# Performance work log

Measured on AMD Instinct MI355X. Metric: run time of the kernel, lower is better.

Reference implementation:

```python
"""Two-layer hybrid decoder trunk: parallel gated branches (Griffin-style merge) of a
causal multi-scale pooling mixer (PoolFormer-style) and causal stick-breaking attention,
each branch widened with a SiLU gate path (Mamba-block style), pre-RMSNorm, residual adds,
final RMSNorm.

Inputs:
  x           (BATCH, SEQ, D_MODEL)               residual stream
  norm_g      (DEPTH, D_MODEL)                    pre-mixer RMSNorm gains
  w_in        (DEPTH, D_MODEL, IN_WIDTH)          single combined input projection
  b_gate      (DEPTH, 2 * D_MODEL)                biases of the two per-channel branch gates
  pool_w      (DEPTH, N_POOL_GROUPS, POOL_GROUP, POOL_GROUP)  per-group linear maps
  pool_scale  (DEPTH, POOL_WIDTH)                 per-channel scale of the pooling mixer
  w_pool_up   (DEPTH, POOL_WIDTH, D_MODEL)        pooling branch -> D_MODEL
  w_attn_up   (DEPTH, ATTN_WIDTH, D_MODEL)        attention branch -> D_MODEL
  w_out       (DEPTH, D_MODEL, D_MODEL)           output projection after the gated merge
  final_g     (D_MODEL,)                          final RMSNorm gain
Output:
  (BATCH, SEQ, D_MODEL)
"""
import jax, jax.numpy as jnp
from jax import lax
import numpy as np

D_MODEL = 1024
BATCH = 4
SEQ = 8192
DEPTH = 2

POOL_WIDTH = D_MODEL // 2
POOL_WINDOWS = (2, 4, 8, 16)
N_POOL_GROUPS = len(POOL_WINDOWS)
POOL_GROUP = POOL_WIDTH // N_POOL_GROUPS
N_HEADS = 8
HEAD_DIM = 64
ATTN_WIDTH = N_HEADS * HEAD_DIM
Q_BLOCK = 128
IN_WIDTH = 2 * POOL_WIDTH + 4 * ATTN_WIDTH + 2 * D_MODEL
RMS_EPS = 1e-6


def rms_norm(x, g):
    xf = x.astype(jnp.float32)
    y = xf * lax.rsqrt(jnp.mean(xf * xf, axis=-1, keepdims=True) + RMS_EPS)
    return (y * g.astype(jnp.float32)).astype(x.dtype)


def multiscale_pool(u, w_group, scale):
    """u: (B, S, POOL_WIDTH). Group g takes the trailing causal mean over POOL_WINDOWS[g]
    positions (available positions only near the start) minus the token itself, then a
    per-group linear map and a per-channel scale."""
    B, S, _ = u.shape
    grp = u.astype(jnp.float32).reshape(B, S, N_POOL_GROUPS, POOL_GROUP)
    cs = jnp.cumsum(grp, axis=1)
    pos = jnp.arange(S)
    means = []
    for g, w in enumerate(POOL_WINDOWS):
        c = cs[:, :, g]
        prev = jnp.pad(c, ((0, 0), (w, 0), (0, 0)))[:, :S]
        cnt = jnp.minimum(pos + 1, w).astype(jnp.float32)[None, :, None]
        means.append((c - prev) / cnt)
    pooled = jnp.stack(means, axis=2) - grp
    mixed = jnp.einsum('bsgc,gcd->bsgd', pooled, w_group.astype(jnp.float32))
    return (mixed.reshape(B, S, POOL_WIDTH) * scale.astype(jnp.float32)).astype(u.dtype)


def stick_breaking_attention(q, k, v):
    """q, k, v: (B, S, H, Dh). A[t,s] = beta[t,s] * prod_{s<j<t} (1 - beta[t,j]),
    beta = sigmoid(q.k / sqrt(Dh)), strictly causal (s < t), no softmax, no positions.
    Swept over blocks of Q_BLOCK queries."""
    B, S, H, Dh = q.shape
    n_blocks = S // Q_BLOCK
    qb = q.reshape(B, n_blocks, Q_BLOCK, H, Dh).transpose(1, 0, 2, 3, 4)
    kf = k.astype(jnp.float32)
    vf = v.astype(jnp.float32)
    key_pos = jnp.arange(S)
    inv_sqrt_d = 1.0 / float(np.sqrt(Dh))

    def one_block(args):
        q_blk, blk = args
        logits = jnp.einsum('bqhd,bkhd->bhqk', q_blk.astype(jnp.float32), kf) * inv_sqrt_d
        q_pos = blk * Q_BLOCK + jnp.arange(Q_BLOCK)
        mask = (key_pos[None, :] < q_pos[:, None])[None, None]
        log_beta = jax.nn.log_sigmoid(logits)
        log_1m_beta = jnp.where(mask, jax.nn.log_sigmoid(-logits), 0.0)
        later = lax.cumsum(log_1m_beta, axis=3, reverse=True) - log_1m_beta
        wts = jnp.where(mask, jnp.exp(log_beta + later), 0.0)
        return jnp.einsum('bhqk,bkhd->bqhd', wts, vf)

    out = lax.map(one_block, (qb, jnp.arange(n_blocks)))
    return out.transpose(1, 0, 2, 3, 4).reshape(B, S, H, Dh).astype(q.dtype)


def setup_inputs(seed: int = 0) -> dict:
    key = jax.random.key(seed)
    ks = jax.random.split(key, 11)
    f32 = jnp.float32
    x = jax.random.normal(ks[0], (BATCH, SEQ, D_MODEL), f32)
    norm_g = 1.0 + 0.05 * jax.random.normal(ks[1], (DEPTH, D_MODEL), f32)
    w_in = jax.random.normal(ks[2], (DEPTH, D_MODEL, IN_WIDTH), f32) * D_MODEL ** -0.5
    b_gate = 0.01 * jax.random.normal(ks[3], (DEPTH, 2 * D_MODEL), f32)
    pool_w = jax.random.normal(ks[4], (DEPTH, N_POOL_GROUPS, POOL_GROUP, POOL_GROUP), f32) * POOL_GROUP ** -0.5
    pool_scale = 1.0 + 0.1 * jax.random.normal(ks[5], (DEPTH, POOL_WIDTH), f32)
    w_pool_up = jax.random.normal(ks[6], (DEPTH, POOL_WIDTH, D_MODEL), f32) * POOL_WIDTH ** -0.5
    w_attn_up = jax.random.normal(ks[7], (DEPTH, ATTN_WIDTH, D_MODEL), f32) * ATTN_WIDTH ** -0.5
    w_out = jax.random.normal(ks[8], (DEPTH, D_MODEL, D_MODEL), f32) * D_MODEL ** -0.5
    final_g = 1.0 + 0.05 * jax.random.normal(ks[9], (D_MODEL,), f32)
    return {"x": x, "norm_g": norm_g, "w_in": w_in, "b_gate": b_gate, "pool_w": pool_w,
            "pool_scale": pool_scale, "w_pool_up": w_pool_up, "w_attn_up": w_attn_up,
            "w_out": w_out, "final_g": final_g}


def reference(x, norm_g, w_in, b_gate, pool_w, pool_scale, w_pool_up, w_attn_up, w_out, final_g):
    B, S, D = x.shape
    splits = np.cumsum([POOL_WIDTH, POOL_WIDTH, ATTN_WIDTH, ATTN_WIDTH, ATTN_WIDTH, ATTN_WIDTH]).tolist()
    for l in range(DEPTH):
        h = rms_norm(x, norm_g[l])
        proj = jnp.einsum('bsd,de->bse', h, w_in[l])
        u_pool, z_pool, q, k, v, z_attn, gate_logits = jnp.split(proj, splits, axis=-1)
        y_pool = multiscale_pool(u_pool, pool_w[l], pool_scale[l]) * jax.nn.silu(z_pool)
        attn = stick_breaking_attention(q.reshape(B, S, N_HEADS, HEAD_DIM),
                                        k.reshape(B, S, N_HEADS, HEAD_DIM),
                                        v.reshape(B, S, N_HEADS, HEAD_DIM))
        y_attn = attn.reshape(B, S, ATTN_WIDTH) * jax.nn.silu(z_attn)
        gates = jax.nn.sigmoid(gate_logits + b_gate[l]).reshape(B, S, 2, D)
        merged = (gates[:, :, 0] * jnp.einsum('bsp,pd->bsd', y_pool, w_pool_up[l])
                  + gates[:, :, 1] * jnp.einsum('bsa,ad->bsd', y_attn, w_attn_up[l]))
        x = x + jnp.einsum('bsd,de->bse', merged, w_out[l])
    return rms_norm(x, final_g)
```

## Files before the change

### kernel.hip

```cpp
#include <hip/hip_runtime.h>
#include <hip/hip_cooperative_groups.h>
#include <cstdio>
#include <cstdint>
namespace cg = cooperative_groups;
namespace pg8 {
#define PG8_LAS __attribute__((address_space(3)))
typedef unsigned short bf16_t;
typedef short bf16x8 __attribute__((ext_vector_type(8)));
typedef float f32x4 __attribute__((ext_vector_type(4)));
typedef unsigned u32x4 __attribute__((ext_vector_type(4)));
constexpr int BM = 256, BK = 64, HALF = 128, HTB = HALF * BK * 2  , STAGE_BYTES = 8 * HTB, NXCD = 8, WGM = 8;

__host__ __device__ __forceinline__ int lds_byte(int r, int c) { const int st = (r >> 4) * 2 + (c >> 5), rr = r & 15, cc = c & 31, ob = rr * 64 + cc * 2; return st * 1024 + (ob ^ (((ob >> 9) & 1) << 5)); }
__host__ __device__ __forceinline__ void stage_rc(int b, int& R, int& C) { const int st = b / 1024, sb = b % 1024, swz = sb ^ (((sb >> 9) & 1) << 5); R = (st >> 1) * 16 + swz / 64; C = (st & 1) * 32 + (swz % 64) / 2; }
__host__ __device__ __forceinline__ int perm32(int rho) { const int n = rho >> 4, i = rho & 15; return 8 * (i >> 2) + 4 * n + (i & 3); }

struct Unit { int pm, pn; };
struct Gemm { const bf16_t* A; const bf16_t* Bt; int M, N, K, lda, ldb; };

struct StaticOrder {
    int nM, nN, nwg, G, c;
    __host__ __device__ void init(int M, int N, int G_, int c_) { nM = M / BM; nN = N / BM; nwg = nM * nN; G = G_; c = c_; }
    __host__ __device__ bool next(int i, Unit& u) const {
        const long L = (long)i * G + c; if (L >= nwg) return false;
        int wgid = (int)L; { const int q = nwg / NXCD, r = nwg % NXCD, xcd = wgid % NXCD, off = wgid / NXCD; wgid = (xcd < r ? xcd * (q + 1) : r * (q + 1) + (xcd - r) * q) + off; }
        const int nig = WGM * nN, gid = wgid / nig, fm = gid * WGM, gsz = (nM - fm) < WGM ? (nM - fm) : WGM;
        u.pm = fm + ((wgid % nig) % gsz); u.pn = (wgid % nig) / gsz; return true;
    }
    __device__ __forceinline__ void a_ready(const Unit&) const {}
    __device__ __forceinline__ void done(const Unit&) const {}
};

__device__ __forceinline__ unsigned cvt_pk_bf16(float lo, float hi) { unsigned r; asm volatile("v_cvt_pk_bf16_f32 %0, %1, %2" : "=v"(r) : "v"(lo), "v"(hi)); return r; }
typedef float f32x2 __attribute__((ext_vector_type(2)));
__device__ __forceinline__ float bf_lo(unsigned u) { return __uint_as_float(u << 16); }
__device__ __forceinline__ float bf_hi(unsigned u) { return __uint_as_float(u & 0xffff0000u); }
__device__ __forceinline__ float sigmoid_f(float v) { return __builtin_amdgcn_rcpf(1.0f + __builtin_amdgcn_exp2f(-1.4426950408889634f * v)); }
constexpr float RMS_EPS_F = 1e-6f;
constexpr float QSCALE = 0.125f * 1.4426950408889634f;

struct EpiProj {
    static constexpr bool PERM = true, AFTER_DRAIN = false;
    bf16_t *VP, *ZP, *Q, *K, *V, *ZA, *G; const float* ssp; const float* bgate;
    __device__ __forceinline__ void operator()(const f32x4 (&acc)[2][2][4][2], const Unit& u, int wr, int wc, int fr, int fq) const {
        const int pn = u.pn; bf16_t* base; int ld, mode, colt; float sc = 1.f;
        if (pn < 12) { const int seg = pn >> 1; colt = (pn & 1) * 256; ld = 512;
            base = seg == 0 ? VP : seg == 1 ? ZP : seg == 2 ? Q : seg == 3 ? K : seg == 4 ? V : ZA;
            mode = (seg == 1 || seg == 5) ? 1 : 0; if (seg == 2) sc = QSCALE; }
        else { base = G; colt = (pn - 12) * 256; ld = 2048; mode = 2; }
        const int row0 = u.pm * BM + wr * 64 + fr, col0 = colt + wc * 32 + 8 * fq;
        f32x4 bv[2][2];
#pragma unroll
        for (int bj = 0; bj < 2; ++bj)
#pragma unroll
            for (int n = 0; n < 2; ++n) bv[bj][n] = (mode == 2) ? *(const f32x4*)(bgate + col0 + bj * HALF + 4 * n) : (f32x4){0.f, 0.f, 0.f, 0.f};
#pragma unroll
        for (int ai = 0; ai < 2; ++ai)
#pragma unroll
            for (int m = 0; m < 4; ++m) { const int row = row0 + ai * HALF + m * 16;
                const f32x4 st = *((const f32x4*)(ssp + (size_t)row * 16) + fq);
                float ss = (st[0] + st[1]) + (st[2] + st[3]); ss += __shfl_xor(ss, 16); ss += __shfl_xor(ss, 32);
                const float rstd = __builtin_amdgcn_rsqf(ss * (1.0f / 1024.0f) + RMS_EPS_F) * sc;
                bf16_t* rowp = base + (size_t)row * ld + col0;
#pragma unroll
                for (int bj = 0; bj < 2; ++bj) { f32x4 v0 = acc[ai][bj][m][0] * rstd, v1 = acc[ai][bj][m][1] * rstd;
                    if (mode == 2) { v0 = v0 + bv[bj][0]; v1 = v1 + bv[bj][1];
#pragma unroll
                        for (int e = 0; e < 4; ++e) { v0[e] = sigmoid_f(v0[e]); v1[e] = sigmoid_f(v1[e]); } }
                    else if (mode == 1) {
#pragma unroll
                        for (int e = 0; e < 4; ++e) { v0[e] = v0[e] * sigmoid_f(v0[e]); v1[e] = v1[e] * sigmoid_f(v1[e]); } }
                    u32x4 w; w.x = cvt_pk_bf16(v0[0], v0[1]); w.y = cvt_pk_bf16(v0[2], v0[3]); w.z = cvt_pk_bf16(v1[0], v1[1]); w.w = cvt_pk_bf16(v1[2], v1[3]);
                    *(u32x4*)(rowp + bj * HALF) = w; } }
    }
};
template <int PASS> struct EpiMerge {
    static constexpr bool PERM = true, AFTER_DRAIN = false;
    bf16_t* MG; const bf16_t* G;
    __device__ __forceinline__ void operator()(const f32x4 (&acc)[2][2][4][2], const Unit& u, int wr, int wc, int fr, int fq) const {
        const int row0 = u.pm * BM + wr * 64 + fr, col0 = u.pn * BM + wc * 32 + 8 * fq;
#pragma unroll
        for (int ai = 0; ai < 2; ++ai)
#pragma unroll
            for (int m = 0; m < 4; ++m) { const int row = row0 + ai * HALF + m * 16;
#pragma unroll
                for (int bj = 0; bj < 2; ++bj) { const int col = col0 + bj * HALF;
                    const u32x4 gq = *(const u32x4*)(G + (size_t)row * 2048 + PASS * 1024 + col);
                    f32x4 v0 = acc[ai][bj][m][0], v1 = acc[ai][bj][m][1];
                    v0[0] *= bf_lo(gq.x); v0[1] *= bf_hi(gq.x); v0[2] *= bf_lo(gq.y); v0[3] *= bf_hi(gq.y);
                    v1[0] *= bf_lo(gq.z); v1[1] *= bf_hi(gq.z); v1[2] *= bf_lo(gq.w); v1[3] *= bf_hi(gq.w);
                    u32x4* mp = (u32x4*)(MG + (size_t)row * 1024 + col);
                    if (PASS == 1) { const u32x4 pq = *mp;
                        v0[0] += bf_lo(pq.x); v0[1] += bf_hi(pq.x); v0[2] += bf_lo(pq.y); v0[3] += bf_hi(pq.y);
                        v1[0] += bf_lo(pq.z); v1[1] += bf_hi(pq.z); v1[2] += bf_lo(pq.w); v1[3] += bf_hi(pq.w); }
                    u32x4 w; w.x = cvt_pk_bf16(v0[0], v0[1]); w.y = cvt_pk_bf16(v0[2], v0[3]); w.z = cvt_pk_bf16(v1[0], v1[1]); w.w = cvt_pk_bf16(v1[2], v1[3]);
                    *mp = w; } }
    }
};
struct EpiOut {
    static constexpr bool PERM = false, AFTER_DRAIN = false;
    const float* xin; float* xout; bf16_t* XG; const float* gnext; float* ssp; int write_xg;
    __device__ __forceinline__ void operator()(const f32x4 (&acc)[2][2][4][2], const Unit& u, int wr, int wc, int fr, int fq) const {
        typedef unsigned u32x2v __attribute__((ext_vector_type(2)));
        const int col0 = u.pn * BM + wc * 32 + 4 * fq;
#pragma unroll
        for (int ai = 0; ai < 2; ++ai)
#pragma unroll
            for (int m = 0; m < 4; ++m) { const int row = u.pm * BM + ai * HALF + wr * 64 + m * 16 + fr; const size_t off = (size_t)row * 1024 + col0; float ss = 0.f;
#pragma unroll
                for (int bj = 0; bj < 2; ++bj)
#pragma unroll
                    for (int n = 0; n < 2; ++n) { const int co = bj * HALF + n * 16;
                        const f32x4 v = *(const f32x4*)(xin + off + co) + acc[ai][bj][m][n];
                        *(f32x4*)(xout + off + co) = v; ss += (v[0] * v[0] + v[1] * v[1]) + (v[2] * v[2] + v[3] * v[3]);
                        if (write_xg) { const f32x4 gg = *(const f32x4*)(gnext + col0 + co); u32x2v w; w.x = cvt_pk_bf16(v[0] * gg[0], v[1] * gg[1]); w.y = cvt_pk_bf16(v[2] * gg[2], v[3] * gg[3]);
                            *(u32x2v*)(XG + off + co) = w; } }
                ss += __shfl_xor(ss, 16); ss += __shfl_xor(ss, 32);
                if (fq == 0) ssp[(size_t)row * 16 + u.pn * 4 + wc] = ss; }
    }
};
template <class Epi, class Sched, bool ALIGN_EPI = false, bool SP2 = false>
__device__ __forceinline__ void gemm_phase(PG8_LAS unsigned char* lds, const Gemm g_in, const Sched& S, const Epi& E) {
    Gemm g = g_in; asm volatile("" : "+s"(g.A), "+s"(g.Bt));
    int tid_ = threadIdx.x; asm volatile("" : "+v"(tid_));
    const int tid = tid_, wid = __builtin_amdgcn_readfirstlane(tid >> 6), lane = tid & 63, wr = wid >> 2, wc = wid & 3, fr = lane & 15, fq = lane >> 4;
    const int K = g.K, nt = K / BK;
    unsigned voffA[2], voffB[2];
#pragma unroll
    for (int i = 0; i < 2; ++i) { int R, C; stage_rc(tid * 16 + i * 8192, R, C); const int Rb = Epi::PERM ? ((R & ~31) + perm32(R & 31)) : R;
        voffA[i] = (unsigned)(R * g.lda + C) * 2u; voffB[i] = (unsigned)(Rb * g.ldb + C) * 2u; }
    const size_t kstep = (size_t)(BK * 2);
    const size_t hstepA = (size_t)HALF * g.lda * 2, hstepB = (size_t)HALF * g.ldb * 2;
    const size_t tstepA = 2 * hstepA, tstepB = 2 * hstepB;
    const unsigned ldsw = (unsigned)wid * 1024u;
    const int aoff = lds_byte(wr * 64 + fr, fq * 8), boff = lds_byte(wc * 32 + fr, fq * 8);
#define PG8_SA(b, h) (((b) * 2 + (h)) * HTB)
#define PG8_SB(b, h) ((4 + (b) * 2 + (h)) * HTB)
#define PG8_STAGE(bufoff, gbase, voff) do { _Pragma("unroll") for (int _i = 0; _i < 2; ++_i) \
        __builtin_amdgcn_global_load_lds((const unsigned*)((const char*)(gbase) + (voff)[_i]), (PG8_LAS unsigned*)(lds + (bufoff) + ldsw + _i * 8192), 16, 0, 0); } while (0)
#define PG8_LDA(dst, b, h) do { _Pragma("unroll") for (int m = 0; m < 4; ++m) _Pragma("unroll") for (int k = 0; k < 2; ++k) dst[m][k] = *(const PG8_LAS bf16x8*)(lds + PG8_SA(b, h) + aoff + m * 2048 + k * 1024); } while (0)
#define PG8_LDB(dst, b, h) do { _Pragma("unroll") for (int n = 0; n < 2; ++n) _Pragma("unroll") for (int k = 0; k < 2; ++k) dst[n][k] = *(const PG8_LAS bf16x8*)(lds + PG8_SB(b, h) + boff + n * 2048 + k * 1024); } while (0)
#define PG8_MMA(ai, bj, At, Bt) do { __builtin_amdgcn_s_setprio(1); _Pragma("unroll") for (int m = 0; m < 4; ++m) _Pragma("unroll") for (int n = 0; n < 2; ++n) _Pragma("unroll") for (int k = 0; k < 2; ++k) \
        acc[ai][bj][m][n] = __builtin_amdgcn_mfma_f32_16x16x32_bf16(Bt[n][k], At[m][k], acc[ai][bj][m][n], 0, 0, 0); __builtin_amdgcn_s_setprio(0); } while (0)
#define PG8_WAIT_V(n) asm volatile("s_waitcnt vmcnt(" #n ")" ::: "memory")
#define PG8_WAIT_L(n) asm volatile("s_waitcnt lgkmcnt(" #n ")" ::: "memory")
#define PG8_BAR __builtin_amdgcn_s_barrier()
#define PG8_SCHED __builtin_amdgcn_sched_barrier(0)
    Unit cur, nxt; int ui = 0;
    if (!S.next(0, cur)) return;
    f32x4 acc[2][2][4][2];
#pragma unroll
    for (int a = 0; a < 2; ++a)
#pragma unroll
        for (int b = 0; b < 2; ++b)
#pragma unroll
            for (int m = 0; m < 4; ++m)
#pragma unroll
                for (int n = 0; n < 2; ++n) acc[a][b][m][n] = (f32x4){0.f, 0.f, 0.f, 0.f};
    bf16x8 At[4][2], B0[2][2], B1[2][2];
    const char* cA = (const char*)g.A + (size_t)cur.pm * tstepA; const char* cB = (const char*)g.Bt + (size_t)cur.pn * tstepB;
    S.a_ready(cur);
    if constexpr (SP2) {
        PG8_STAGE(PG8_SB(0, 0), cB, voffB); PG8_STAGE(PG8_SB(0, 1), cB + hstepB, voffB); PG8_STAGE(PG8_SA(0, 0), cA, voffA); PG8_STAGE(PG8_SA(0, 1), cA + hstepA, voffA);
        if (wr == 1) PG8_BAR;
        PG8_WAIT_V(2); PG8_BAR;
        PG8_STAGE(PG8_SB(1, 0), cB + kstep, voffB); PG8_STAGE(PG8_SA(1, 0), cA + kstep, voffA); PG8_STAGE(PG8_SB(1, 1), cB + hstepB + kstep, voffB);
        PG8_WAIT_V(6); PG8_BAR;
    } else {
        PG8_STAGE(PG8_SB(0, 0), cB, voffB); PG8_STAGE(PG8_SA(0, 0), cA, voffA); PG8_STAGE(PG8_SB(0, 1), cB + hstepB, voffB); PG8_STAGE(PG8_SA(0, 1), cA + hstepA, voffA);
        if (wr == 1) PG8_BAR;
        PG8_WAIT_V(4); PG8_BAR;
        PG8_STAGE(PG8_SB(1, 0), cB + kstep, voffB); PG8_STAGE(PG8_SA(1, 0), cA + kstep, voffA); PG8_STAGE(PG8_SB(1, 1), cB + hstepB + kstep, voffB);
        PG8_WAIT_V(6); PG8_BAR;
    }
    for (;;) {
        const bool has_next = S.next(ui + 1, nxt);
        const char* nA = has_next ? (const char*)g.A + (size_t)nxt.pm * tstepA : cA; const char* nB = has_next ? (const char*)g.Bt + (size_t)nxt.pn * tstepB : cB;
        for (int t = 0; t < nt; t += 2) {
            const bool last = (t == nt - 2);
            const char* a1 = cA + (size_t)(t + 1) * kstep;
            const char* a2 = last ? nA : cA + (size_t)(t + 2) * kstep; const char* b2 = last ? nB : cB + (size_t)(t + 2) * kstep;
            const char* a3 = a2 + kstep; const char* b3 = b2 + kstep;
            if (last && has_next) S.a_ready(nxt);
            if constexpr (SP2) {
            PG8_LDB(B0, 0, 0); PG8_LDB(B1, 0, 1); PG8_SCHED; PG8_LDA(At, 0, 0); PG8_STAGE(PG8_SA(1, 1), a1 + hstepA, voffA);
            PG8_WAIT_V(8); PG8_WAIT_L(0); PG8_BAR; PG8_MMA(0, 0, At, B0); PG8_MMA(0, 1, At, B1); PG8_BAR; PG8_SCHED;
            PG8_LDA(At, 0, 1); PG8_STAGE(PG8_SB(0, 0), b2, voffB); PG8_STAGE(PG8_SB(0, 1), b2 + hstepB, voffB); PG8_STAGE(PG8_SA(0, 0), a2, voffA);
            PG8_WAIT_V(8); PG8_WAIT_L(0); PG8_BAR; PG8_MMA(1, 0, At, B0); PG8_MMA(1, 1, At, B1); PG8_BAR; PG8_SCHED;
            PG8_LDB(B0, 1, 0); PG8_LDB(B1, 1, 1); PG8_SCHED; PG8_LDA(At, 1, 0); PG8_STAGE(PG8_SA(0, 1), a2 + hstepA, voffA);
            PG8_WAIT_V(8); PG8_WAIT_L(0); PG8_BAR; PG8_MMA(0, 0, At, B0); PG8_MMA(0, 1, At, B1); PG8_BAR; PG8_SCHED;
            PG8_LDA(At, 1, 1); PG8_STAGE(PG8_SB(1, 0), b3, voffB); PG8_STAGE(PG8_SB(1, 1), b3 + hstepB, voffB); PG8_STAGE(PG8_SA(1, 0), a3, voffA);
            PG8_WAIT_V(8); PG8_WAIT_L(0); PG8_BAR; PG8_MMA(1, 0, At, B0); PG8_MMA(1, 1, At, B1); PG8_BAR; PG8_SCHED;
            } else {
            PG8_LDB(B0, 0, 0); PG8_SCHED; PG8_LDA(At, 0, 0); PG8_STAGE(PG8_SA(1, 1), a1 + hstepA, voffA);
            PG8_WAIT_L(8); PG8_BAR; PG8_WAIT_L(0); PG8_MMA(0, 0, At, B0); PG8_BAR; PG8_SCHED;
            PG8_LDB(B1, 0, 1); PG8_STAGE(PG8_SB(0, 0), b2, voffB);
            PG8_BAR; PG8_WAIT_L(0); PG8_MMA(0, 1, At, B1); PG8_BAR;
            PG8_LDA(At, 0, 1); PG8_STAGE(PG8_SA(0, 0), a2, voffA);
            PG8_BAR; PG8_WAIT_L(0); PG8_MMA(1, 0, At, B0); PG8_BAR; PG8_SCHED;
            PG8_STAGE(PG8_SB(0, 1), b2 + hstepB, voffB);
            PG8_WAIT_V(6); PG8_BAR; PG8_MMA(1, 1, At, B1); PG8_BAR;
            PG8_LDB(B0, 1, 0); PG8_SCHED; PG8_LDA(At, 1, 0); PG8_STAGE(PG8_SA(0, 1), a2 + hstepA, voffA);
            PG8_WAIT_L(8); PG8_BAR; PG8_WAIT_L(0); PG8_MMA(0, 0, At, B0); PG8_BAR; PG8_SCHED;
            PG8_LDB(B1, 1, 1); PG8_STAGE(PG8_SB(1, 0), b3, voffB);
            PG8_BAR; PG8_WAIT_L(0); PG8_MMA(0, 1, At, B1); PG8_BAR;
            PG8_LDA(At, 1, 1); PG8_STAGE(PG8_SA(1, 0), a3, voffA);
            PG8_BAR; PG8_WAIT_L(0); PG8_MMA(1, 0, At, B0); PG8_BAR; PG8_SCHED;
            PG8_STAGE(PG8_SB(1, 1), b3 + hstepB, voffB);
            PG8_WAIT_V(6); PG8_BAR; PG8_MMA(1, 1, At, B1); PG8_BAR;
            }
        }
        if constexpr (ALIGN_EPI) { if (wr == 0) PG8_BAR; }
        if constexpr (!Epi::AFTER_DRAIN) { int fr_ = fr, fq_ = fq; asm volatile("" : "+v"(fr_), "+v"(fq_));   E(acc, cur, wr, wc, fr_, fq_); S.done(cur); }
        if (!has_next) break;
#pragma unroll
        for (int a = 0; a < 2; ++a)
#pragma unroll
            for (int b = 0; b < 2; ++b)
#pragma unroll
                for (int m = 0; m < 4; ++m)
#pragma unroll
                    for (int n = 0; n < 2; ++n) acc[a][b][m][n] = (f32x4){0.f, 0.f, 0.f, 0.f};
        cur = nxt; cA = nA; cB = nB; ++ui;
        if constexpr (ALIGN_EPI) { if (wr == 1) PG8_BAR; }
    }
    PG8_WAIT_V(0);
    if constexpr (!ALIGN_EPI) { if (wr == 0) PG8_BAR; }
    PG8_BAR;
    if constexpr (Epi::AFTER_DRAIN) { E.fused(acc, cur, wr, wc, fr, fq, lds, wid, lane); S.done(cur); }
#undef PG8_SA
#undef PG8_SB
#undef PG8_STAGE
#undef PG8_LDA
#undef PG8_LDB
#undef PG8_MMA
#undef PG8_WAIT_V
#undef PG8_WAIT_L
#undef PG8_BAR
#undef PG8_SCHED
}
}
#define LAS __attribute__((address_space(3)))
typedef unsigned short bf16;
typedef unsigned v4u __attribute__((ext_vector_type(4)));
typedef unsigned v2u __attribute__((ext_vector_type(2)));
typedef float f32x4 __attribute__((ext_vector_type(4)));
typedef float f32x16 __attribute__((ext_vector_type(16)));
typedef short bf16x8 __attribute__((ext_vector_type(8)));
typedef short s16x4 __attribute__((ext_vector_type(4)));
constexpr int NB = 4, SEQ = 8192, DM = 1024, T = NB * SEQ, NIN = 5120, NH = 8;
constexpr size_t MiB = 1u << 20;
constexpr size_t WS_BAR = 0, BAR_ZERO_BYTES = 16384;
constexpr size_t WS_SSP = 1 * MiB;
constexpr size_t WS_W = 4 * MiB, W_LAYER = 14 * MiB;
constexpr size_t WS_XG = 32 * MiB;
constexpr size_t WS_VP = 96 * MiB, WS_ZP = 128 * MiB, WS_Q = 160 * MiB, WS_K = 192 * MiB, WS_V = 224 * MiB, WS_ZA = 256 * MiB;
constexpr size_t WS_G = 288 * MiB;
constexpr size_t WS_Y = 416 * MiB;
constexpr size_t WS_MG = WS_Q;
constexpr size_t WS_END = 480 * MiB;
constexpr int LDS_BYTES = 147456;
constexpr int LDS_MISC = 135168;
constexpr int NWAVES = 8, NTHREADS = 512;
constexpr int REP_P0 = 1, REP_P1 = 1, REP_P2 = 1, REP_P3A = 1, REP_SYNC = 1, REP_P3B = 1, REP_FIN = 1;

__device__ __forceinline__ unsigned f2bf(float f) { unsigned u = __builtin_bit_cast(unsigned, f); return (u + 0x7fffu + ((u >> 16) & 1u)) >> 16; }
__device__ __forceinline__ unsigned pk2(float lo, float hi) { return f2bf(lo) | (f2bf(hi) << 16); }
typedef float f32x2_t __attribute__((ext_vector_type(2))); typedef __bf16 bf16x2_t __attribute__((ext_vector_type(2)));
__device__ __forceinline__ unsigned cvtpk(float lo, float hi) { f32x2_t v = {lo, hi}; bf16x2_t b = __builtin_convertvector(v, bf16x2_t); return __builtin_bit_cast(unsigned, b); }
__device__ __forceinline__ float bflo(unsigned u) { return __uint_as_float(u << 16); }
__device__ __forceinline__ float bfhi(unsigned u) { return __uint_as_float(u & 0xffff0000u); }
__device__ __forceinline__ float wave_sum(float v) {
#pragma unroll
    for (int o = 1; o < 64; o <<= 1) v += __shfl_xor(v, o);
    return v;
}
#define LDS_WAIT() asm volatile("s_waitcnt lgkmcnt(0)" ::: "memory")

__device__ __forceinline__ void tr_item(const float* W, int ldw, bf16* WT, int ldt, int k0, int n0, int trow0, int tcol0, LAS float* scr, int lane) {
#pragma unroll 8
    for (int i = 0; i < 32; ++i) { const int kk = 2 * i + (lane >> 5); scr[kk * 33 + (lane & 31)] = W[(size_t)(k0 + kk) * ldw + n0 + (lane & 31)]; }
    LDS_WAIT();
    const int c = lane & 7;
#pragma unroll
    for (int j = 0; j < 4; ++j) { const int n = (lane >> 3) + 8 * j; const LAS float* s = scr + (8 * c) * 33 + n;
        v4u o; o.x = pk2(s[0 * 33], s[1 * 33]); o.y = pk2(s[2 * 33], s[3 * 33]); o.z = pk2(s[4 * 33], s[5 * 33]); o.w = pk2(s[6 * 33], s[7 * 33]);
        *(v4u*)(WT + (size_t)(trow0 + n) * ldt + tcol0 + 8 * c) = o; }
    LDS_WAIT();
}

#define RLX_AGENT __ATOMIC_RELAXED, __HIP_MEMORY_SCOPE_AGENT
#define XB_TMO      128
#define XB_XCNT(j)  (256  + 64 * (j))
#define XB_XSUB(j)  (1280 + 64 * (j))
#define XB_XGEN(j)  (2304 + 64 * (j))
#define XB_TOP      3328
#define XB_TOPGEN   3392
#define XCD_BAR_WORDS 3456
#define XB_SPIN_CAP (1u << 18)

__device__ __forceinline__ unsigned xb_ld(unsigned* p)              { return __hip_atomic_load(p, __ATOMIC_RELAXED, __HIP_MEMORY_SCOPE_AGENT); }
__device__ __forceinline__ unsigned xb_add(unsigned* p, unsigned v) { return __hip_atomic_fetch_add(p, v, __ATOMIC_RELAXED, __HIP_MEMORY_SCOPE_AGENT); }
__device__ __forceinline__ unsigned xb_xcc_id() { return (unsigned)__builtin_amdgcn_s_getreg((3 << 11) | 20) & 0xFu; }
#define XB_SPIN(cond, bar) do { unsigned _sp = 0; while (cond) { __builtin_amdgcn_s_sleep(1); \
    if ((++_sp & 255u) == 0u) { if (xb_ld(&(bar)[XB_TMO])) break; if (_sp > XB_SPIN_CAP) { atomicAdd(&(bar)[XB_TMO], 1u); break; } } } } while (0)

struct XcdBarrier {
    unsigned* bar; unsigned x;
    volatile LAS unsigned* st;
};

__device__ __forceinline__ XcdBarrier xcd_barrier_post(unsigned* bar, volatile LAS unsigned* st) {
    XcdBarrier b; b.bar = bar; b.x = xb_xcc_id(); b.st = st;
    if (threadIdx.x == 0) (void)xb_add(&bar[XB_XCNT(b.x)], 1u);
    return b;
}
__device__ __forceinline__ void xcd_barrier_complete(unsigned* bar, unsigned x, unsigned& nloc, unsigned& nx) {
    const unsigned G = gridDim.x * gridDim.y * gridDim.z;
    unsigned sum, cnt, mine, sp = 0u;
    for (;;) {
        sum = 0u; cnt = 0u; mine = 0u;
#pragma unroll
        for (unsigned j = 0; j < 16; ++j) { const unsigned c = xb_ld(&bar[XB_XCNT(j)]); sum += c; cnt += (c > 0u) ? 1u : 0u; mine = (j == x) ? c : mine; }
        if (sum == G) break;
        __builtin_amdgcn_s_sleep(1);
        if ((++sp & 255u) == 0u) { if (xb_ld(&bar[XB_TMO])) break; if (sp > XB_SPIN_CAP) { atomicAdd(&bar[XB_TMO], 1u); break; } }
    }
    nloc = mine > 0u ? mine : 1u; nx = cnt > 0u ? cnt : 1u;
}

__device__ __forceinline__ void xcd_barrier(const XcdBarrier& b) {
    asm volatile("s_waitcnt vmcnt(0)" ::: "memory");
    __syncthreads();
    if (threadIdx.x == 0) {
        unsigned* bar = b.bar;
        __builtin_amdgcn_s_waitcnt(0);
        unsigned nloc = b.st[0], nx = b.st[1];
        if (nloc == 0u) { xcd_barrier_complete(bar, b.x, nloc, nx); b.st[0] = nloc; b.st[1] = nx; }
        const unsigned old = xb_add(&bar[XB_XSUB(b.x)], 1u);
        const unsigned gen = old / nloc;
        if (old + 1u == (gen + 1u) * nloc) {
            __builtin_amdgcn_fence(__ATOMIC_RELEASE, "agent");
            asm volatile("s_waitcnt vmcnt(0)" ::: "memory");
            const unsigned og = xb_add(&bar[XB_TOP], 1u);
            const unsigned tg = og / nx;
// ... 132 lines not shown
struct Args { const float* in[10]; float* out; unsigned char* ws; };
__global__ void __launch_bounds__(NTHREADS, 2) fwd_megakernel(Args args) {
    extern __shared__ __attribute__((aligned(16))) unsigned char lds_raw[];
    LAS unsigned char* lds = (LAS unsigned char*)lds_raw;
    const int tid = threadIdx.x, lane = tid & 63, wave = __builtin_amdgcn_readfirstlane(tid >> 6);
    const int G = gridDim.x, bx = blockIdx.x, vcu = (G % 8 == 0) ? (bx % 8) * (G / 8) + bx / 8 : bx;
    const int gw = vcu * NWAVES + wave, NGW = G * NWAVES;
    volatile LAS unsigned* MISC = (volatile LAS unsigned*)(lds + LDS_MISC);
    if (tid < 4) MISC[tid] = 0u;
    __syncthreads();
    const XcdBarrier bar = xcd_barrier_post((unsigned*)(args.ws + WS_BAR), MISC);
    const float* x = args.in[0]; const float* norm_g = args.in[1]; const float* w_in = args.in[2]; const float* b_gate = args.in[3]; const float* pool_w = args.in[4];
    const float* pool_scale = args.in[5]; const float* w_pool_up = args.in[6]; const float* w_attn_up = args.in[7]; const float* w_out = args.in[8]; const float* final_g = args.in[9];
    float* out = args.out; unsigned char* ws = args.ws;
    float* SSP = (float*)(ws + WS_SSP);
    bf16* XG = (bf16*)(ws + WS_XG); bf16* VP = (bf16*)(ws + WS_VP); bf16* ZP = (bf16*)(ws + WS_ZP); bf16* Qb = (bf16*)(ws + WS_Q); bf16* Kb = (bf16*)(ws + WS_K);
    bf16* Vb = (bf16*)(ws + WS_V); bf16* ZA = (bf16*)(ws + WS_ZA); bf16* Gt = (bf16*)(ws + WS_G); bf16* Yb = (bf16*)(ws + WS_Y); bf16* MG = (bf16*)(ws + WS_MG);

#pragma nounroll
    for (int rep = 0; rep < REP_P0; ++rep) {
        LAS float* PW = (LAS float*)lds; LAS float* WI = (LAS float*)(lds + 65536);
        for (int it = vcu; it < 256; it += G) {
            const int l = it >> 7, g = (it >> 5) & 3, k0 = (it & 31) * 32;
            const float* pw = pool_w + ((size_t)l * 4 + g) * 16384; const float* wi = w_in + (size_t)l * DM * NIN + (size_t)k0 * NIN + g * 128;
            __syncthreads();
#pragma unroll 4
            for (int i = 0; i < 32; ++i) PW[tid + 512 * i] = pw[tid + 512 * i];
#pragma unroll
            for (int i = 0; i < 8; ++i) { const int idx = tid + 512 * i; WI[idx] = wi[(size_t)(idx >> 7) * NIN + (idx & 127)]; }
            __syncthreads();
            const int d = tid & 127, kq = tid >> 7; float acc[8];
#pragma unroll
            for (int e = 0; e < 8; ++e) acc[e] = 0.f;
            for (int c = 0; c < 128; ++c) { const float p = PW[c * 128 + d];
#pragma unroll
                for (int e = 0; e < 8; ++e) acc[e] += WI[(kq * 8 + e) * 128 + c] * p; }
            const float sc = pool_scale[l * 512 + g * 128 + d];
            v4u o; o.x = pk2(acc[0] * sc, acc[1] * sc); o.y = pk2(acc[2] * sc, acc[3] * sc); o.z = pk2(acc[4] * sc, acc[5] * sc); o.w = pk2(acc[6] * sc, acc[7] * sc);
            bf16* wt = (bf16*)(ws + WS_W + (size_t)l * W_LAYER);
            *(v4u*)(wt + (size_t)(g * 128 + d) * 1024 + k0 + kq * 8) = o;
        }
        __syncthreads();
        LAS float* scr = (LAS float*)(lds + wave * 16384);
        for (int it = gw; it < 6656; it += NGW) {
            const int l = it / 3328; int r = it % 3328;
            bf16* win_t = (bf16*)(ws + WS_W + (size_t)l * W_LAYER); bf16* wpa_t = win_t + (size_t)NIN * 1024; bf16* wout_t = wpa_t + (size_t)1024 * 1024;
            if (r < 2304) { const int kb = r / 144, nb = r % 144; tr_item(w_in + (size_t)l * DM * NIN, NIN, win_t, 1024, kb * 64, 512 + nb * 32, 512 + nb * 32, kb * 64, scr, lane); continue; } r -= 2304;
            if (r < 256) { const int kb = r / 32, nb = r % 32; tr_item(w_pool_up + (size_t)l * 512 * 1024, 1024, wpa_t, 1024, kb * 64, nb * 32, nb * 32, kb * 64, scr, lane); continue; } r -= 256;
            if (r < 256) { const int kb = r / 32, nb = r % 32; tr_item(w_attn_up + (size_t)l * 512 * 1024, 1024, wpa_t, 1024, kb * 64, nb * 32, nb * 32, 512 + kb * 64, scr, lane); continue; } r -= 256;
            { const int kb = r / 32, nb = r % 32; tr_item(w_out + (size_t)l * 1024 * 1024, 1024, wout_t, 1024, kb * 64, nb * 32, nb * 32, kb * 64, scr, lane); }
        }
        for (int m = gw; m < T; m += NGW) {
            const f32x4* xr = (const f32x4*)(x + (size_t)m * DM) + lane; const f32x4* gr = (const f32x4*)norm_g + lane;
            f32x4 v[4]; float s = 0.f;
#pragma unroll
            for (int jx = 0; jx < 4; ++jx) { v[jx] = xr[64 * jx]; s += (v[jx][0] * v[jx][0] + v[jx][1] * v[jx][1]) + (v[jx][2] * v[jx][2] + v[jx][3] * v[jx][3]); }
            s = wave_sum(s);
            v2u* o8 = (v2u*)(XG + (size_t)m * DM) + lane;
#pragma unroll
            for (int jx = 0; jx < 4; ++jx) { const f32x4 gg = gr[64 * jx]; v2u o; o.x = pk2(v[jx][0] * gg[0], v[jx][1] * gg[1]); o.y = pk2(v[jx][2] * gg[2], v[jx][3] * gg[3]); o8[64 * jx] = o; }
            if (lane < 16) SSP[(size_t)m * 16 + lane] = (lane == 0) ? s : 0.f;
        }
    }
    xcd_barrier(bar);

    for (int l = 0; l < 2; ++l) {
        const bf16* win_t = (const bf16*)(ws + WS_W + (size_t)l * W_LAYER); const bf16* wpa_t = win_t + (size_t)NIN * 1024; const bf16* wout_t = wpa_t + (size_t)1024 * 1024;
#pragma nounroll
        for (int rep = 0; rep < REP_P1; ++rep) {   pg8::Gemm g{XG, win_t, T, NIN, DM, DM, DM}; pg8::StaticOrder S; S.init(T, NIN, G, bx);
            pg8::EpiProj E{VP, ZP, Qb, Kb, Vb, ZA, Gt, SSP, b_gate + l * 2048};
            pg8::gemm_phase<pg8::EpiProj, pg8::StaticOrder, true, true>(lds, g, S, E); }
#pragma nounroll
        for (int rep = 0; rep < REP_SYNC; ++rep) xcd_barrier(bar);
#pragma nounroll
        for (int rep = 0; rep < REP_P2; ++rep) {   LAS unsigned char* vl = lds + wave * 8192;
            int ln = lane; asm volatile("" : "+v"(ln));
            for (int u = gw; u < NB * NH * (SEQ / 32); u += NGW) { const int qt = u & 255, bh = u >> 8; attn_unit(Qb, Kb, Vb, ZA, Yb, bh >> 3, bh & 7, qt, vl, ln); }
            for (int wt = gw; wt < (T / 32) * 4; wt += NGW) { const int g = wt & 3, tblk = wt >> 2;
                if (g == 0) pool_wave_task<2>(VP, ZP, Yb, 0, tblk, ln); else if (g == 1) pool_wave_task<4>(VP, ZP, Yb, 1, tblk, ln);
                else if (g == 2) pool_wave_task<8>(VP, ZP, Yb, 2, tblk, ln); else pool_wave_task<16>(VP, ZP, Yb, 3, tblk, ln); } }
        xcd_barrier(bar);
#pragma nounroll
        for (int rep = 0; rep < REP_P3A; ++rep) {   pg8::StaticOrder S; S.init(T, DM, G, bx);
            { pg8::Gemm g{Yb, wpa_t, T, DM, 512, 1024, 1024}; pg8::EpiMerge<0> E{MG, Gt}; pg8::gemm_phase<pg8::EpiMerge<0>, pg8::StaticOrder, true, true>(lds, g, S, E); }
            { pg8::Gemm g{Yb + 512, wpa_t + 512, T, DM, 512, 1024, 1024}; pg8::EpiMerge<1> E{MG, Gt}; pg8::gemm_phase<pg8::EpiMerge<1>, pg8::StaticOrder, true, true>(lds, g, S, E); } }
        xcd_barrier(bar);
#pragma nounroll
        for (int rep = 0; rep < (l == 0 ? REP_P3B : 1); ++rep) {   pg8::Gemm g{MG, wout_t, T, DM, DM, DM, DM}; pg8::StaticOrder S; S.init(T, DM, G, bx);
            pg8::EpiOut E{l == 0 ? x : (const float*)out, out, XG, norm_g + 1024, SSP, l == 0 ? 1 : 0};
            pg8::gemm_phase<pg8::EpiOut, pg8::StaticOrder, true, true>(lds, g, S, E); }
        xcd_barrier(bar);
    }
#pragma nounroll
    for (int rep = 0; rep < REP_FIN; ++rep)
    for (int m = gw; m < T; m += NGW) {
        float ss = SSP[(size_t)m * 16 + (lane & 15)];
        ss += __shfl_xor(ss, 1); ss += __shfl_xor(ss, 2); ss += __shfl_xor(ss, 4); ss += __shfl_xor(ss, 8);
        const float rstd = __builtin_amdgcn_rsqf(ss * (1.0f / 1024.0f) + 1e-6f);
        f32x4* xr = (f32x4*)(out + (size_t)m * DM) + lane; const f32x4* gr = (const f32x4*)final_g + lane;
        f32x4* xw = (rep == REP_FIN - 1) ? xr : (f32x4*)((float*)(ws + WS_G) + (size_t)m * DM) + lane;
#pragma unroll
        for (int jx = 0; jx < 4; ++jx) { const f32x4 v = xr[64 * jx]; xw[64 * jx] = v * rstd * gr[64 * jx]; }
    }
}

extern "C" void kernel_launch(void* const* d_in, const int* in_sizes, int n_in, void* d_out, int out_size, void* d_ws, size_t ws_size, hipStream_t stream) {
    static int grid = 0;
    if (grid == 0) {
        if (n_in != 10 || in_sizes[0] != T * DM || out_size != T * DM || ws_size < WS_END) { fprintf(stderr, "kernel_launch: unexpected shapes / workspace (ws %zu, need %zu)\n", ws_size, (size_t)WS_END); grid = -1; return; }
        int dev = 0, cus = 0, per_cu = 0;
        hipGetDevice(&dev); hipDeviceGetAttribute(&cus, hipDeviceAttributeMultiprocessorCount, dev);
        hipFuncSetAttribute((const void*)fwd_megakernel, hipFuncAttributeMaxDynamicSharedMemorySize, LDS_BYTES);
        hipOccupancyMaxActiveBlocksPerMultiprocessor(&per_cu, (const void*)fwd_megakernel, NTHREADS, LDS_BYTES);
        if (per_cu < 1) { fprintf(stderr, "kernel_launch: occupancy query says %d blocks per CU\n", per_cu); per_cu = 1; }
        grid = cus * per_cu;
    }
    if (grid < 0) return;
    if (hipMemsetAsync((char*)d_ws + WS_BAR, 0, BAR_ZERO_BYTES, stream) != hipSuccess) { fprintf(stderr, "kernel_launch: memset of the barrier words failed\n"); return; }
    Args a{};
    for (int i = 0; i < 10; ++i) a.in[i] = (const float*)d_in[i];
    a.out = (float*)d_out; a.ws = (unsigned char*)d_ws;
    void* kargs[] = {&a};
    hipError_t e = hipLaunchCooperativeKernel((const void*)fwd_megakernel, dim3(grid), dim3(NTHREADS), kargs, LDS_BYTES, stream);
    if (e != hipSuccess) fprintf(stderr, "cooperative launch failed: %s (grid %d)\n", hipGetErrorString(e), grid);
}
```

Measured before the change: 1.499 ms.

## Fuse merge GEMMs into one K=1024 pass and final RMSNorm into output GEMM

The two separate K=512 merge GEMMs, which round-trip the partial merged tensor through memory, become a single K=1024 GEMM. Halfway through the K loop the accumulator is rescaled by the ratio of the pool gate to the attention gate, and at the end it is multiplied by the attention gate, so each branch ends up weighted by its own gate. On the last layer, when the grid is 256 blocks, the final RMSNorm is folded into the output-projection epilogue. That epilogue exchanges per-row partial sums of squares through global memory and waits on an atomic counter until all four column tiles of a row block have reported, which removes the separate final normalization pass. The gate-ratio trick adds reciprocal error and relies on clamping gates above a tiny minimum. The cross-block spin wait assumes all four tiles of a row block are resident at the same time, which could deadlock or time out otherwise.

```diff
diff --git a/kernel.hip b/kernel.hip
--- a/kernel.hip
+++ b/kernel.hip
@@ -40,7 +40,7 @@
 constexpr float QSCALE = 0.125f * 1.4426950408889634f;
 
 struct EpiProj {
-    static constexpr bool PERM = true, AFTER_DRAIN = false;
+    static constexpr bool PERM = true, AFTER_DRAIN = false, HAS_MID = false;
     bf16_t *VP, *ZP, *Q, *K, *V, *ZA, *G; const float* ssp; const float* bgate;
     __device__ __forceinline__ void operator()(const f32x4 (&acc)[2][2][4][2], const Unit& u, int wr, int wc, int fr, int fq) const {
         const int pn = u.pn; bf16_t* base; int ld, mode, colt; float sc = 1.f;
@@ -75,7 +75,7 @@
     }
 };
 template <int PASS> struct EpiMerge {
-    static constexpr bool PERM = true, AFTER_DRAIN = false;
+    static constexpr bool PERM = true, AFTER_DRAIN = false, HAS_MID = false;
     bf16_t* MG; const bf16_t* G;
     __device__ __forceinline__ void operator()(const f32x4 (&acc)[2][2][4][2], const Unit& u, int wr, int wc, int fr, int fq) const {
         const int row0 = u.pm * BM + wr * 64 + fr, col0 = u.pn * BM + wc * 32 + 8 * fq;
@@ -97,8 +97,42 @@
                     *mp = w; } }
     }
 };
+struct EpiMergeMid {
+    static constexpr bool PERM = true, AFTER_DRAIN = false, HAS_MID = true;
+    bf16_t* MG; const bf16_t* G;
+    static constexpr float GMIN = 7.8886090522101181e-31f;
+    __device__ __forceinline__ void mid(f32x4 (&acc)[2][2][4][2], const Unit& u, int wr, int wc, int fr, int fq) const {
+        const int row0 = u.pm * BM + wr * 64 + fr, col0 = u.pn * BM + wc * 32 + 8 * fq;
+#pragma unroll
+        for (int ai = 0; ai < 2; ++ai)
+#pragma unroll
+            for (int m = 0; m < 4; ++m) { const int row = row0 + ai * HALF + m * 16;
+#pragma unroll
+                for (int bj = 0; bj < 2; ++bj) { const bf16_t* gp = G + (size_t)row * 2048 + col0 + bj * HALF;
+                    const u32x4 a = *(const u32x4*)gp, b = *(const u32x4*)(gp + 1024);
+                    f32x4& v0 = acc[ai][bj][m][0]; f32x4& v1 = acc[ai][bj][m][1];
+                    v0[0] *= bf_lo(a.x) * __builtin_amdgcn_rcpf(__builtin_fmaxf(bf_lo(b.x), GMIN)); v0[1] *= bf_hi(a.x) * __builtin_amdgcn_rcpf(__builtin_fmaxf(bf_hi(b.x), GMIN));
+                    v0[2] *= bf_lo(a.y) * __builtin_amdgcn_rcpf(__builtin_fmaxf(bf_lo(b.y), GMIN)); v0[3] *= bf_hi(a.y) * __builtin_amdgcn_rcpf(__builtin_fmaxf(bf_hi(b.y), GMIN));
+                    v1[0] *= bf_lo(a.z) * __builtin_amdgcn_rcpf(__builtin_fmaxf(bf_lo(b.z), GMIN)); v1[1] *= bf_hi(a.z) * __builtin_amdgcn_rcpf(__builtin_fmaxf(bf_hi(b.z), GMIN));
+                    v1[2] *= bf_lo(a.w) * __builtin_amdgcn_rcpf(__builtin_fmaxf(bf_lo(b.w), GMIN)); v1[3] *= bf_hi(a.w) * __builtin_amdgcn_rcpf(__builtin_fmaxf(bf_hi(b.w), GMIN)); } }
+    }
+    __device__ __forceinline__ void operator()(const f32x4 (&acc)[2][2][4][2], const Unit& u, int wr, int wc, int fr, int fq) const {
+        const int row0 = u.pm * BM + wr * 64 + fr, col0 = u.pn * BM + wc * 32 + 8 * fq;
+#pragma unroll
+        for (int ai = 0; ai < 2; ++ai)
+#pragma unroll
+            for (int m = 0; m < 4; ++m) { const int row = row0 + ai * HALF + m * 16;
+#pragma unroll
+                for (int bj = 0; bj < 2; ++bj) { const int col = col0 + bj * HALF;
+                    const u32x4 b = *(const u32x4*)(G + (size_t)row * 2048 + 1024 + col);
+                    const f32x4 v0 = acc[ai][bj][m][0], v1 = acc[ai][bj][m][1];
+                    u32x4 w; w.x = cvt_pk_bf16(v0[0] * __builtin_fmaxf(bf_lo(b.x), GMIN), v0[1] * __builtin_fmaxf(bf_hi(b.x), GMIN)); w.y = cvt_pk_bf16(v0[2] * __builtin_fmaxf(bf_lo(b.y), GMIN), v0[3] * __builtin_fmaxf(bf_hi(b.y), GMIN));
+                    w.z = cvt_pk_bf16(v1[0] * __builtin_fmaxf(bf_lo(b.z), GMIN), v1[1] * __builtin_fmaxf(bf_hi(b.z), GMIN)); w.w = cvt_pk_bf16(v1[2] * __builtin_fmaxf(bf_lo(b.w), GMIN), v1[3] * __builtin_fmaxf(bf_hi(b.w), GMIN));
+                    *(u32x4*)(MG + (size_t)row * 1024 + col) = w; } }
+    }
+};
 struct EpiOut {
-    static constexpr bool PERM = false, AFTER_DRAIN = false;
+    static constexpr bool PERM = false, AFTER_DRAIN = false, HAS_MID = false;
     const float* xin; float* xout; bf16_t* XG; const float* gnext; float* ssp; int write_xg;
     __device__ __forceinline__ void operator()(const f32x4 (&acc)[2][2][4][2], const Unit& u, int wr, int wc, int fr, int fq) const {
         typedef unsigned u32x2v __attribute__((ext_vector_type(2)));
@@ -117,6 +151,56 @@
                             *(u32x2v*)(XG + off + co) = w; } }
                 ss += __shfl_xor(ss, 16); ss += __shfl_xor(ss, 32);
                 if (fq == 0) ssp[(size_t)row * 16 + u.pn * 4 + wc] = ss; }
+    }
+};
+
+struct EpiOutNorm {
+    static constexpr bool PERM = false, AFTER_DRAIN = false, HAS_MID = false;
+    const float* xin; float* out; const float* fg; float* xbuf; unsigned* cnt; PG8_LAS unsigned char* lx;
+    __device__ __forceinline__ void operator()(f32x4 (&acc)[2][2][4][2], const Unit& u, int wr, int wc, int fr, int fq) const {
+        PG8_LAS float* P = (PG8_LAS float*)lx;
+        PG8_LAS float* S = (PG8_LAS float*)(lx + 4096);
+        const int col0 = u.pn * BM + wc * 32 + 4 * fq, wid = wr * 4 + wc, lane = fq * 16 + fr;
+#pragma unroll
+        for (int ai = 0; ai < 2; ++ai)
+#pragma unroll
+            for (int m = 0; m < 4; ++m) { const int rl = ai * HALF + wr * 64 + m * 16 + fr; const size_t off = (size_t)(u.pm * BM + rl) * 1024 + col0; float ss = 0.f;
+#pragma unroll
+                for (int bj = 0; bj < 2; ++bj)
+#pragma unroll
+                    for (int n = 0; n < 2; ++n) { const f32x4 v = *(const f32x4*)(xin + off + bj * HALF + n * 16) + acc[ai][bj][m][n]; acc[ai][bj][m][n] = v;
+                        ss += (v[0] * v[0] + v[1] * v[1]) + (v[2] * v[2] + v[3] * v[3]); }
+                ss += __shfl_xor(ss, 16); ss += __shfl_xor(ss, 32);
+                if (fq == 0) P[rl * 4 + wc] = ss;
+                if (m & 1) asm volatile("" ::: "memory"); }
+        asm volatile("s_waitcnt lgkmcnt(0)" ::: "memory"); __builtin_amdgcn_s_barrier(); asm volatile("" ::: "memory");
+        const int rowl = wid * 32 + (lane & 31);
+        if (lane < 32) { const float ts = (P[rowl * 4 + 0] + P[rowl * 4 + 1]) + (P[rowl * 4 + 2] + P[rowl * 4 + 3]);
+            __hip_atomic_store(xbuf + ((size_t)(u.pm * BM + rowl) * 4 + u.pn), ts, __ATOMIC_RELAXED, __HIP_MEMORY_SCOPE_AGENT); }
+        asm volatile("s_waitcnt vmcnt(0)" ::: "memory");
+        if (lane == 0) __hip_atomic_fetch_add(cnt + 64 * u.pm, 1u, __ATOMIC_RELAXED, __HIP_MEMORY_SCOPE_AGENT);
+        if (wid == 0) { unsigned spins = 0;
+            while ((unsigned)__builtin_amdgcn_readfirstlane(__hip_atomic_load(cnt + 64 * u.pm, __ATOMIC_RELAXED, __HIP_MEMORY_SCOPE_AGENT)) < 32u) { __builtin_amdgcn_s_sleep(2); if (++spins > (1u << 22)) break; }
+            __builtin_amdgcn_fence(__ATOMIC_ACQUIRE, "agent"); }
+        asm volatile("s_waitcnt vmcnt(0) lgkmcnt(0)" ::: "memory"); __builtin_amdgcn_s_barrier(); asm volatile("" ::: "memory");
+        if (lane < 32) { const float* slot = xbuf + (size_t)(u.pm * BM + rowl) * 4; float q = 0.f;
+#pragma unroll
+            for (int t = 0; t < 4; ++t) q += __hip_atomic_load(slot + t, __ATOMIC_RELAXED, __HIP_MEMORY_SCOPE_AGENT);
+            S[rowl] = __builtin_amdgcn_rsqf(q * (1.0f / 1024.0f) + RMS_EPS_F); }
+        asm volatile("s_waitcnt lgkmcnt(0)" ::: "memory"); __builtin_amdgcn_s_barrier(); asm volatile("" ::: "memory");
+        f32x4 gv[2][2];
+#pragma unroll
+        for (int bj = 0; bj < 2; ++bj)
+#pragma unroll
+            for (int n = 0; n < 2; ++n) gv[bj][n] = *(const f32x4*)(fg + col0 + bj * HALF + n * 16);
+#pragma unroll
+        for (int ai = 0; ai < 2; ++ai)
+#pragma unroll
+            for (int m = 0; m < 4; ++m) { const int rl = ai * HALF + wr * 64 + m * 16 + fr; const float rs = S[rl]; const size_t off = (size_t)(u.pm * BM + rl) * 1024 + col0;
+#pragma unroll
+                for (int bj = 0; bj < 2; ++bj)
+#pragma unroll
+                    for (int n = 0; n < 2; ++n) *(f32x4*)(out + off + bj * HALF + n * 16) = acc[ai][bj][m][n] * rs * gv[bj][n]; }
     }
 };
 template <class Epi, class Sched, bool ALIGN_EPI = false, bool SP2 = false>
@@ -177,6 +261,7 @@
         const bool has_next = S.next(ui + 1, nxt);
         const char* nA = has_next ? (const char*)g.A + (size_t)nxt.pm * tstepA : cA; const char* nB = has_next ? (const char*)g.Bt + (size_t)nxt.pn * tstepB : cB;
         for (int t = 0; t < nt; t += 2) {
+            if constexpr (Epi::HAS_MID) { if (t == (nt >> 1)) { int fr_ = fr, fq_ = fq; asm volatile("" : "+v"(fr_), "+v"(fq_)); E.mid(acc, cur, wr, wc, fr_, fq_); } }
             const bool last = (t == nt - 2);
             const char* a1 = cA + (size_t)(t + 1) * kstep;
             const char* a2 = last ? nA : cA + (size_t)(t + 2) * kstep; const char* b2 = last ? nB : cB + (size_t)(t + 2) * kstep;
@@ -250,7 +335,8 @@
 typedef short s16x4 __attribute__((ext_vector_type(4)));
 constexpr int NB = 4, SEQ = 8192, DM = 1024, T = NB * SEQ, NIN = 5120, NH = 8;
 constexpr size_t MiB = 1u << 20;
-constexpr size_t WS_BAR = 0, BAR_ZERO_BYTES = 16384;
+constexpr size_t WS_BAR = 0, WS_PCNT = 16384, BAR_ZERO_BYTES = 65536;
+constexpr size_t WS_XBUF = 3 * MiB;
 constexpr size_t WS_SSP = 1 * MiB;
 constexpr size_t WS_W = 4 * MiB, W_LAYER = 14 * MiB;
 constexpr size_t WS_XG = 32 * MiB;
@@ -260,7 +346,8 @@
 constexpr size_t WS_MG = WS_Q;
 constexpr size_t WS_END = 480 * MiB;
 constexpr int LDS_BYTES = 147456;
-constexpr int LDS_MISC = 135168;
+constexpr int LDS_XTAB = 131072;
+constexpr int LDS_MISC = 139264;
 constexpr int NWAVES = 8, NTHREADS = 512;
 constexpr int REP_P0 = 1, REP_P1 = 1, REP_P2 = 1, REP_P3A = 1, REP_SYNC = 1, REP_P3B = 1, REP_FIN = 1;
 
@@ -559,15 +646,21 @@
         xcd_barrier(bar);
 #pragma nounroll
         for (int rep = 0; rep < REP_P3A; ++rep) {   pg8::StaticOrder S; S.init(T, DM, G, bx);
-            { pg8::Gemm g{Yb, wpa_t, T, DM, 512, 1024, 1024}; pg8::EpiMerge<0> E{MG, Gt}; pg8::gemm_phase<pg8::EpiMerge<0>, pg8::StaticOrder, true, true>(lds, g, S, E); }
-            { pg8::Gemm g{Yb + 512, wpa_t + 512, T, DM, 512, 1024, 1024}; pg8::EpiMerge<1> E{MG, Gt}; pg8::gemm_phase<pg8::EpiMerge<1>, pg8::StaticOrder, true, true>(lds, g, S, E); } }
+            { pg8::Gemm g{Yb, wpa_t, T, DM, DM, DM, DM}; pg8::EpiMergeMid E{MG, Gt}; pg8::gemm_phase<pg8::EpiMergeMid, pg8::StaticOrder, true, true>(lds, g, S, E); } }
         xcd_barrier(bar);
+        const bool fuse_norm = (l == 1 && G == 256);
+        if (!fuse_norm) {
 #pragma nounroll
         for (int rep = 0; rep < (l == 0 ? REP_P3B : 1); ++rep) {   pg8::Gemm g{MG, wout_t, T, DM, DM, DM, DM}; pg8::StaticOrder S; S.init(T, DM, G, bx);
             pg8::EpiOut E{l == 0 ? x : (const float*)out, out, XG, norm_g + 1024, SSP, l == 0 ? 1 : 0};
             pg8::gemm_phase<pg8::EpiOut, pg8::StaticOrder, true, true>(lds, g, S, E); }
         xcd_barrier(bar);
-    }
+        } else {
+            pg8::Gemm g{MG, wout_t, T, DM, DM, DM, DM}; pg8::StaticOrder S; S.init(T, DM, G, bx);
+            pg8::EpiOutNorm E{out, out, final_g, (float*)(ws + WS_XBUF), (unsigned*)(ws + WS_PCNT), lds + LDS_XTAB};
+            pg8::gemm_phase<pg8::EpiOutNorm, pg8::StaticOrder, true, true>(lds, g, S, E); }
+    }
+    if (G != 256) {
 #pragma nounroll
     for (int rep = 0; rep < REP_FIN; ++rep)
     for (int m = gw; m < T; m += NGW) {
@@ -578,6 +671,7 @@
         f32x4* xw = (rep == REP_FIN - 1) ? xr : (f32x4*)((float*)(ws + WS_G) + (size_t)m * DM) + lane;
 #pragma unroll
         for (int jx = 0; jx < 4; ++jx) { const f32x4 v = xr[64 * jx]; xw[64 * jx] = v * rstd * gr[64 * jx]; }
+    }
     }
 }
 
```

Result: faster. 1.439 ms (-4.0%).
